# Kernel optimization log

Hardware: AMD Instinct MI355X
Metric: run time of the kernel (lower is better)

## Reference

```python
import math
import jax, jax.numpy as jnp
from jax import lax

D_MODEL = 1024
BATCH = 4
SEQ = 8192
DEPTH = 1
DEC_BATCH = 8
DEC_SEQ = 32
PAST_LEN = 4096

CHUNK = 64
GDN_HEADS = 4
GDN_DK = 128
GDN_DV = 128
GDN_CONV = 4
DIFF_HEADS = 4
DIFF_DH = 64
DIFF_DV = 2 * DIFF_DH
ROPE_THETA = 10000.0
Q_BLOCK = 128
D_FF = 2816
FFN_CONV = 3
LN_EPS = 1e-5
RMS_EPS = 1e-6
NEG_INF = -1e30

GDN_QK = GDN_HEADS * GDN_DK
GDN_V = GDN_HEADS * GDN_DV
GDN_QKV = 2 * GDN_QK + GDN_V
DIFF_QK = DIFF_HEADS * 2 * DIFF_DH
DIFF_V = DIFF_HEADS * DIFF_DV
D_IN = GDN_QKV + GDN_V + 2 * GDN_HEADS + 2 * DIFF_QK + DIFF_V
D_MIX = GDN_V + DIFF_V
DEEPNORM_ALPHA = (2 * DEPTH) ** 0.25
DEEPNORM_BETA = (8 * DEPTH) ** -0.25


def layer_norm(x, g, b):
    xf = x.astype(jnp.float32)
    mu = jnp.mean(xf, -1, keepdims=True)
    var = jnp.mean(jnp.square(xf - mu), -1, keepdims=True)
    return ((xf - mu) * lax.rsqrt(var + LN_EPS) * g + b).astype(x.dtype)


def rms_norm(x, w):
    xf = x.astype(jnp.float32)
    return (xf * lax.rsqrt(jnp.mean(xf * xf, -1, keepdims=True) + RMS_EPS) * w).astype(x.dtype)


def l2norm(x):
    xf = x.astype(jnp.float32)
    return (xf * lax.rsqrt(jnp.sum(xf * xf, -1, keepdims=True) + 1e-6)).astype(x.dtype)


def causal_dwconv(x, buf, w):
    width = w.shape[0]
    T = x.shape[1]
    xp = jnp.concatenate([buf.astype(x.dtype), x], axis=1)
    y = sum(xp[:, j:j + T] * w[j] for j in range(width))
    return y, xp[:, T:]


def rope(x, pos):
    half = DIFF_DH // 2
    inv = ROPE_THETA ** (-jnp.arange(half, dtype=jnp.float32) * (2.0 / DIFF_DH))
    ang = pos.astype(jnp.float32)[:, None] * inv[None, :]
    cos = jnp.cos(ang)[:, None, None, :]
    sin = jnp.sin(ang)[:, None, None, :]
    xf = x.astype(jnp.float32)
    x1, x2 = xf[..., :half], xf[..., half:]
    return jnp.concatenate([x1 * cos - x2 * sin, x2 * cos + x1 * sin], -1).astype(x.dtype)


def gdn_chunked(q, k, v, g, beta, s0, chunk):
    f32 = jnp.float32
    B, T, H, Dk = q.shape
    Dv = v.shape[-1]
    N = T // chunk

    def split(t):
        t = t.astype(f32).reshape(B, N, chunk, H, *t.shape[3:])
        return jnp.moveaxis(t, (1, 3), (0, 2))

    qc = split(q) * (Dk ** -0.5)
    kc = split(k)
    vc = split(v)
    bc = split(beta)
    gc = jnp.cumsum(split(g), axis=-1)
    idx = jnp.arange(chunk)
    incl = idx[:, None] >= idx[None, :]
    decay = jnp.exp(jnp.where(incl, gc[..., :, None] - gc[..., None, :], -jnp.inf))
    kb = kc * bc[..., None]
    a_low = jnp.where(idx[:, None] > idx[None, :],
                      jnp.einsum('nbhid,nbhjd->nbhij', kb, kc) * decay, 0.0)
    eye = jnp.eye(chunk, dtype=f32)
    t_inv = lax.linalg.triangular_solve(eye + a_low, jnp.broadcast_to(eye, a_low.shape),
                                        left_side=True, lower=True, unit_diagonal=True)
    u = t_inv @ (vc * bc[..., None])
    w = t_inv @ (kb * jnp.exp(gc)[..., None])
    qk = jnp.einsum('nbhid,nbhjd->nbhij', qc, kc) * decay

    def step(S, xs):
        q_i, k_i, u_i, w_i, g_i, qk_i = xs
        v_new = u_i - w_i @ S
        o_i = (q_i * jnp.exp(g_i)[..., None]) @ S + qk_i @ v_new
        g_last = g_i[..., -1:]
        S = S * jnp.exp(g_last)[..., None] + jnp.einsum(
            'bhcd,bhce->bhde', k_i * jnp.exp(g_last - g_i)[..., None], v_new)
        return S, o_i

    S, o = lax.scan(step, s0.astype(f32), (qc, kc, u, w, gc, qk))
    o = jnp.moveaxis(o, (0, 2), (1, 3)).reshape(B, T, H, Dv)
    return o.astype(v.dtype), S.astype(s0.dtype)


def diff_attention(q, k, v, q_pos, k_pos, lam):
    B, Tq = q.shape[:2]
    nqb = max(Tq // Q_BLOCK, 1)
    bq = Tq // nqb
    qb = jnp.moveaxis(q.reshape(B, nqb, bq, *q.shape[2:]), 1, 0)
    pb = q_pos.reshape(nqb, bq)
    k_chunk = k_pos // CHUNK
    scale = DIFF_DH ** -0.5

    def block(args):
        qi, pi = args
        mask = k_chunk[None, :] <= (pi // CHUNK)[:, None]
        s = jnp.einsum('bqhmd,bkhmd->bhmqk', qi, k).astype(jnp.float32) * scale
        p = jax.nn.softmax(jnp.where(mask, s, NEG_INF), axis=-1)
        a = p[:, :, 0] - lam * p[:, :, 1]
        return jnp.einsum('bhqk,bkhd->bqhd', a.astype(v.dtype), v)

    o = lax.map(block, (qb, pb))
    return jnp.moveaxis(o, 0, 1).reshape(B, Tq, *o.shape[3:])


def trunk_layer(x, pos, k_past, v_past, s0, conv_qkv_buf, conv_ffn_buf, p, lam_init):
    f32 = jnp.float32
    B, T, _ = x.shape
    h = x @ p["w_in"]
    o1 = GDN_QKV
    o2 = o1 + GDN_V
    o3 = o2 + GDN_HEADS
    o4 = o3 + GDN_HEADS
    o5 = o4 + DIFF_QK
    o6 = o5 + DIFF_QK
    qkv_a, gate_a, a_a, b_a = h[..., :o1], h[..., o1:o2], h[..., o2:o3], h[..., o3:o4]
    q_b, k_b, v_b = h[..., o4:o5], h[..., o5:o6], h[..., o6:]

    qkv_c, new_conv_qkv = causal_dwconv(qkv_a, conv_qkv_buf, p["gdn_conv_w"])
    qkv_c = jax.nn.silu(qkv_c)
    qa = l2norm(qkv_c[..., :GDN_QK].reshape(B, T, GDN_HEADS, GDN_DK))
    ka = l2norm(qkv_c[..., GDN_QK:2 * GDN_QK].reshape(B, T, GDN_HEADS, GDN_DK))
    va = qkv_c[..., 2 * GDN_QK:].reshape(B, T, GDN_HEADS, GDN_DV)
    g = -jnp.exp(p["gdn_a_log"].astype(f32)) * jax.nn.softplus(
        a_a.astype(f32) + p["gdn_dt_bias"].astype(f32))
    beta = jax.nn.sigmoid(b_a.astype(f32))
    chunk = CHUNK if T % CHUNK == 0 else T
    oa, s_new = gdn_chunked(qa, ka, va, g, beta, s0, chunk)
    oa = rms_norm(oa, p["gdn_norm_w"]) * jax.nn.silu(gate_a.reshape(B, T, GDN_HEADS, GDN_DV))

    qd = rope(q_b.reshape(B, T, DIFF_HEADS, 2, DIFF_DH), pos)
    kd = rope(k_b.reshape(B, T, DIFF_HEADS, 2, DIFF_DH), pos)
    vd = v_b.reshape(B, T, DIFF_HEADS, DIFF_DV)
    new_k = kd.reshape(B, T, DIFF_HEADS, 2 * DIFF_DH)
    if k_past is None:
        k_all, v_all, k_pos = kd, vd, pos
    else:
        past = k_past.shape[1]
        k_all = jnp.concatenate(
            [k_past.reshape(B, past, DIFF_HEADS, 2, DIFF_DH).astype(kd.dtype), kd], axis=1)
        v_all = jnp.concatenate([v_past.astype(vd.dtype), vd], axis=1)
        k_pos = jnp.concatenate([jnp.arange(past, dtype=pos.dtype), pos])
    lv = p["diff_lambda"].astype(f32)
    lam = jnp.exp(jnp.sum(lv[0] * lv[1])) - jnp.exp(jnp.sum(lv[2] * lv[3])) + lam_init
    ob = diff_attention(qd, k_all, v_all, pos, k_pos, lam)
    ob = rms_norm(ob, p["diff_subln_w"]) * (1.0 - lam_init)

    mix = jnp.concatenate([oa.reshape(B, T, GDN_V), ob.reshape(B, T, DIFF_V).astype(oa.dtype)],
                          axis=-1) @ p["w_o"]
    x = layer_norm(DEEPNORM_ALPHA * x + mix, p["ln1_g"], p["ln1_b"])

    u, new_conv_ffn = causal_dwconv(x @ p["w_up"], conv_ffn_buf, p["ffn_conv_w"])
    u = u + p["ffn_conv_b"]
    y = (jax.nn.silu(u[..., :D_FF]) * u[..., D_FF:]) @ p["w_down"]
    x = layer_norm(DEEPNORM_ALPHA * x + y, p["ln2_g"], p["ln2_b"])
    return x, new_k, vd, s_new, new_conv_qkv, new_conv_ffn


def setup_inputs(seed: int = 0) -> dict:
    key = jax.random.key(seed)
    ks = jax.random.split(key, 26)
    f32 = jnp.float32

    def nrm(k, shape, s):
        return jax.random.normal(k, shape, f32) * s

    L = DEPTH
    dt = jnp.exp(jax.random.uniform(ks[10], (L, GDN_HEADS), f32, math.log(1e-3), math.log(1e-1)))
    return {
        "x_prompt": nrm(ks[0], (BATCH, SEQ, D_MODEL), 1.0),
        "x_sample": nrm(ks[1], (DEC_BATCH, DEC_SEQ, D_MODEL), 1.0),
        "cache_k": nrm(ks[2], (L, DEC_BATCH, PAST_LEN, DIFF_HEADS, 2 * DIFF_DH), 1.0),
        "cache_v": nrm(ks[3], (L, DEC_BATCH, PAST_LEN, DIFF_HEADS, DIFF_DV), 1.0),
        "state_gdn": nrm(ks[4], (L, DEC_BATCH, GDN_HEADS, GDN_DK, GDN_DV), 0.5),
        "state_conv_qkv": nrm(ks[5], (L, DEC_BATCH, GDN_CONV - 1, GDN_QKV), 1.0),
        "state_conv_ffn": nrm(ks[6], (L, DEC_BATCH, FFN_CONV - 1, 2 * D_FF), 1.0),
        "w_in": nrm(ks[7], (L, D_MODEL, D_IN), D_MODEL ** -0.5),
        "gdn_conv_w": nrm(ks[8], (L, GDN_CONV, GDN_QKV), GDN_CONV ** -0.5),
        "gdn_a_log": jnp.log(jax.random.uniform(ks[9], (L, GDN_HEADS), f32, 1.0, 16.0)),
        "gdn_dt_bias": dt + jnp.log(-jnp.expm1(-dt)),
        "gdn_norm_w": 1.0 + nrm(ks[11], (L, GDN_DV), 0.02),
        "diff_lambda": nrm(ks[12], (L, 4, DIFF_DH), 0.1),
        "diff_subln_w": 1.0 + nrm(ks[13], (L, DIFF_DV), 0.02),
        "w_o": nrm(ks[14], (L, D_MIX, D_MODEL), D_MIX ** -0.5 * DEEPNORM_BETA),
        "ln1_g": 1.0 + nrm(ks[15], (L, D_MODEL), 0.02),
        "ln1_b": nrm(ks[16], (L, D_MODEL), 0.02),
        "w_up": nrm(ks[17], (L, D_MODEL, 2 * D_FF), D_MODEL ** -0.5),
        "ffn_conv_w": nrm(ks[18], (L, FFN_CONV, 2 * D_FF), FFN_CONV ** -0.5),
        "ffn_conv_b": nrm(ks[19], (L, 2 * D_FF), 0.02),
        "w_down": nrm(ks[20], (L, D_FF, D_MODEL), D_FF ** -0.5 * DEEPNORM_BETA),
        "ln2_g": 1.0 + nrm(ks[21], (L, D_MODEL), 0.02),
        "ln2_b": nrm(ks[22], (L, D_MODEL), 0.02),
    }


def reference(x_prompt, x_sample, cache_k, cache_v, state_gdn, state_conv_qkv, state_conv_ffn,
              w_in, gdn_conv_w, gdn_a_log, gdn_dt_bias, gdn_norm_w, diff_lambda, diff_subln_w,
              w_o, ln1_g, ln1_b, w_up, ffn_conv_w, ffn_conv_b, w_down, ln2_g, ln2_b):
    Bp, Tp, _ = x_prompt.shape
    Ts = x_sample.shape[1]
    past = cache_k.shape[2]
    pos_p = jnp.arange(Tp, dtype=jnp.int32)
    pos_s = past + jnp.arange(Ts, dtype=jnp.int32)
    xp, xs = x_prompt, x_sample
    outs_p, outs_s = [], []
    for l in range(DEPTH):
        p = {"w_in": w_in[l], "gdn_conv_w": gdn_conv_w[l], "gdn_a_log": gdn_a_log[l],
             "gdn_dt_bias": gdn_dt_bias[l], "gdn_norm_w": gdn_norm_w[l],
             "diff_lambda": diff_lambda[l], "diff_subln_w": diff_subln_w[l], "w_o": w_o[l],
             "ln1_g": ln1_g[l], "ln1_b": ln1_b[l], "w_up": w_up[l], "ffn_conv_w": ffn_conv_w[l],
             "ffn_conv_b": ffn_conv_b[l], "w_down": w_down[l], "ln2_g": ln2_g[l], "ln2_b": ln2_b[l]}
        lam_init = 0.8 - 0.6 * math.exp(-0.3 * l)
        s0_p = jnp.zeros((Bp, GDN_HEADS, GDN_DK, GDN_DV), jnp.float32)
        cq0_p = jnp.zeros((Bp, GDN_CONV - 1, GDN_QKV), xp.dtype)
        cf0_p = jnp.zeros((Bp, FFN_CONV - 1, 2 * D_FF), xp.dtype)
        xp, kp, vp, sp, cqp, cfp = trunk_layer(xp, pos_p, None, None, s0_p, cq0_p, cf0_p, p, lam_init)
        xs, ksn, vsn, ssn, cqs, cfs = trunk_layer(xs, pos_s, cache_k[l], cache_v[l], state_gdn[l],
                                                  state_conv_qkv[l], state_conv_ffn[l], p, lam_init)
        outs_p.append((kp, vp, sp, cqp, cfp))
        outs_s.append((ksn, vsn, ssn, cqs, cfs))

    def stk(outs, i):
        return jnp.stack([o[i] for o in outs])
# ... rest of the reference not shown
```

## Files before the change

kernel.hip:

```cpp
#include <hip/hip_runtime.h>
#include <hip/hip_cooperative_groups.h>
#include <cstdio>
namespace cg = cooperative_groups;
#ifndef GREP_WHICH
#define GREP_WHICH 0
#endif
#ifndef AREP
#define AREP 1
#endif
#ifndef SREP
#define SREP 1
#endif

typedef unsigned short bf16_t;
typedef short bf16x8 __attribute__((ext_vector_type(8)));
typedef short s16x4 __attribute__((ext_vector_type(4)));
typedef float f32x4 __attribute__((ext_vector_type(4)));
typedef float f32x16 __attribute__((ext_vector_type(16)));
typedef unsigned u32x4 __attribute__((ext_vector_type(4)));
typedef unsigned u32x2 __attribute__((ext_vector_type(2)));
#define DI __device__ __forceinline__

constexpr int D = 1024, TP = 8192, BP = 4, MP = BP * TP, BS = 8, TS = 32, MS = BS * TS, M = MP + MS, PAST = 4096;
constexpr int DIN = 3592, NH1 = 3584, DFF = 2816, NUP = 2 * DFF;
// ... 178 lines not shown
                const int c = c0 + u * nb * 512;
                st[u] = 0;
                if (c < nchunk) {
                    const int col8 = c & 63, r = c >> 6, b = r / TKS, pp = r % TKS;
                    dsto[u] = ((size_t)MP + (size_t)b * TKS + pp) * 512 + col8 * 8;
                    if (pp < PAST) { const float* sp = p.cache_k + ((size_t)(b * PAST + pp) * 512 + col8 * 8); v0[u] = *(const f32x4*)sp; v1[u] = *(const f32x4*)(sp + 4); st[u] = 1; }
                    else if (pp >= PAST + TS) st[u] = 2;
                }
            }
#pragma unroll
            for (int u = 0; u < 4; ++u) {
                if (st[u] == 1) { u32x4 o; o.x = pk2(v0[u].x, v0[u].y); o.y = pk2(v0[u].z, v0[u].w); o.z = pk2(v1[u].x, v1[u].y); o.w = pk2(v1[u].z, v1[u].w); *(u32x4*)(KALL + dsto[u]) = o; }
                else if (st[u] == 2) *(u32x4*)(KALL + dsto[u]) = (u32x4){0u, 0u, 0u, 0u};
            }
        }
    }
    {
        bf16_t* VTS = (bf16_t*)(ws + WS_R6) + VT_S_OFF;
        bf16_t* t = (bf16_t*)dyn_smem;
        f32x4 cvv[4];
        auto ldv = [&](int it, f32x4 (&v)[4]) {
            const int blk = it % 65, bh = it / 65, b = bh >> 2, h = bh & 3;
            if (blk < 64) {
#pragma unroll
                for (int i = 0; i < 4; ++i) { const int id = tid + 512 * i, key = id >> 5, c4 = id & 31;
                    v[i] = *(const f32x4*)(p.cache_v + ((size_t)(b * PAST + blk * 64 + key) * 512 + h * 128 + c4 * 4)); }
            }
        };
        if (bid < BS * 4 * 65) ldv(bid, cvv);
        for (int it = bid; it < BS * 4 * 65; it += nb) {
            const int blk = it % 65, bh = it / 65;
            f32x4 nvv[4];
            if (it + nb < BS * 4 * 65) ldv(it + nb, nvv);
            if (blk < 64) {
                __syncthreads();
#pragma unroll
                for (int i = 0; i < 4; ++i) {
                    const int id = tid + 512 * i, key = id >> 5, c4 = id & 31;
                    const f32x4 v = cvv[i];
                    bf16_t* d = t + key * 130 + c4 * 4;
                    *(unsigned*)d = pk2(v.x, v.y); *(unsigned*)(d + 2) = pk2(v.z, v.w);
                }
                __syncthreads();
                const int dv = tid >> 2, part = tid & 3;
                unsigned o[8];
#pragma unroll
                for (int i = 0; i < 8; ++i) { const int k0 = part * 16 + 2 * i; o[i] = (unsigned)t[k0 * 130 + dv] | ((unsigned)t[(k0 + 1) * 130 + dv] << 16); }
                bf16_t* dst = VTS + ((size_t)(bh * 128 + dv) * TKS + blk * 64 + part * 16);
                *(u32x4*)dst = (u32x4){o[0], o[1], o[2], o[3]}; *(u32x4*)(dst + 8) = (u32x4){o[4], o[5], o[6], o[7]};
            } else {
                if (tid < 128) { bf16_t* dst = VTS + ((size_t)(bh * 128 + tid) * TKS + PAST + TS);
#pragma unroll
                    for (int i = 0; i < 4; ++i) *(u32x4*)(dst + 8 * i) = (u32x4){0u, 0u, 0u, 0u}; }
            }
#pragma unroll
            for (int i = 0; i < 4; ++i) cvv[i] = nvv[i];
        }
        __syncthreads();
    }
}

constexpr int BM = 256, BK = 64, HALF = 128, NXCD = 8, WGM = 8, HT = HALF * BK;
DI void stage_rc(int b, int& R, int& C) {
    const int st = b / 1024, sb = b % 1024, swz = sb ^ (((sb >> 9) & 1) << 5);
    R = (st >> 1) * 16 + swz / 64; C = (st & 1) * 32 + (swz % 64) / 2;
}
DI int lds_byte(int r, int c) {
    const int st = (r >> 4) * 2 + (c >> 5), rr = r & 15, cc = c & 31, ob = rr * 64 + cc * 2;
    return st * 1024 + (ob ^ (((ob >> 9) & 1) << 5));
}

#define SHM ((bf16_t*)dyn_smem)
#define SA(b, h) (SHM + ((b) * 2 + (h)) * HT)
#define SB(b, h) (SHM + (4 + (b) * 2 + (h)) * HT)
#define STAGE(P, BASE, br, kt) do { const bf16_t* _gb = (BASE) + ((long)(br) * K + (long)(kt) * BK); \
      __builtin_amdgcn_global_load_lds((const unsigned*)(_gb + so0), (unsigned*)((char*)(P) + wlds), 16, 0, 0); \
      __builtin_amdgcn_global_load_lds((const unsigned*)(_gb + 64 * K + so0), (unsigned*)((char*)(P) + wlds + 8192), 16, 0, 0); } while (0)
#define LDA(dst, b, h) for (int m = 0; m < 4; ++m) for (int k = 0; k < 2; ++k) \
    dst[m][k] = *reinterpret_cast<const bf16x8*>((char*)SA(b, h) + lds_byte(wr * 64 + m * 16 + fr, k * 32 + fq * 8))
#define LDB(dst, b, h) for (int n = 0; n < 2; ++n) for (int k = 0; k < 2; ++k) \
    dst[n][k] = *reinterpret_cast<const bf16x8*>((char*)SB(b, h) + lds_byte(wc * 32 + n * 16 + fr, k * 32 + fq * 8))
#define MMA(ai, bj, At, Bt_) do { __builtin_amdgcn_s_setprio(1); \
    for (int m = 0; m < 4; ++m) for (int n = 0; n < 2; ++n) for (int k = 0; k < 2; ++k) \
      acc[ai][bj][m][n] = __builtin_amdgcn_mfma_f32_16x16x32_bf16(At[m][k], Bt_[n][k], acc[ai][bj][m][n], 0, 0, 0); \
    __builtin_amdgcn_s_setprio(0); } while (0)
#define WAIT_V(n) asm volatile("s_waitcnt vmcnt(" #n ")" ::: "memory")
#define WAIT_L(n) asm volatile("s_waitcnt lgkmcnt(" #n ")" ::: "memory")
#define BAR __builtin_amdgcn_s_barrier()
#define SCHED __builtin_amdgcn_sched_barrier(0)

template <int K> DI void gemm_tile(const bf16_t* __restrict__ A, const bf16_t* __restrict__ Bt, const int brow, const int bcol, f32x4 (&acc)[2][2][4][2]) {
    const int wid = threadIdx.x >> 6, lane = threadIdx.x & 63, wr = wid >> 2, wc = wid & 3, fr = lane & 15, fq = lane >> 4;
    unsigned so0;
    { int _r, _c; stage_rc(threadIdx.x * 16, _r, _c); so0 = (unsigned)(_r * K + _c); }
    const int wlds = __builtin_amdgcn_readfirstlane((int)(threadIdx.x >> 6) << 10);
#pragma unroll
    for (int a = 0; a < 2; ++a)
#pragma unroll
        for (int b = 0; b < 2; ++b)
#pragma unroll
            for (int m = 0; m < 4; ++m)
#pragma unroll
                for (int n = 0; n < 2; ++n) acc[a][b][m][n] = (f32x4){0.f, 0.f, 0.f, 0.f};
    bf16x8 At[4][2], B0[2][2], B1[2][2];
    constexpr int nt = K / BK;
    STAGE(SB(0, 0), Bt, bcol, 0); STAGE(SA(0, 0), A, brow, 0);
    STAGE(SB(0, 1), Bt, bcol + HALF, 0); STAGE(SA(0, 1), A, brow + HALF, 0);
    if (wr == 1) BAR;
    WAIT_V(4); BAR;
    STAGE(SB(1, 0), Bt, bcol, 1); STAGE(SA(1, 0), A, brow, 1); STAGE(SB(1, 1), Bt, bcol + HALF, 1);
    WAIT_V(6); BAR;
    for (int t = 0; t < nt - 2; t += 2) {
        LDB(B0, 0, 0); SCHED; LDA(At, 0, 0); STAGE(SA(1, 1), A, brow + HALF, t + 1);
        WAIT_L(8); BAR; WAIT_L(0); MMA(0, 0, At, B0); BAR; SCHED;
        LDB(B1, 0, 1); STAGE(SB(0, 0), Bt, bcol, t + 2);
        BAR; WAIT_L(0); MMA(0, 1, At, B1); BAR;
        LDA(At, 0, 1); STAGE(SA(0, 0), A, brow, t + 2);
        BAR; WAIT_L(0); MMA(1, 0, At, B0); BAR; SCHED;
        STAGE(SB(0, 1), Bt, bcol + HALF, t + 2);
        WAIT_V(6); BAR; MMA(1, 1, At, B1); BAR;
        LDB(B0, 1, 0); SCHED; LDA(At, 1, 0); STAGE(SA(0, 1), A, brow + HALF, t + 2);
        WAIT_L(8); BAR; WAIT_L(0); MMA(0, 0, At, B0); BAR; SCHED;
        LDB(B1, 1, 1); STAGE(SB(1, 0), Bt, bcol, t + 3);
        BAR; WAIT_L(0); MMA(0, 1, At, B1); BAR;
        LDA(At, 1, 1); STAGE(SA(1, 0), A, brow, t + 3);
        BAR; WAIT_L(0); MMA(1, 0, At, B0); BAR; SCHED;
        STAGE(SB(1, 1), Bt, bcol + HALF, t + 3);
        WAIT_V(6); BAR; MMA(1, 1, At, B1); BAR;
    }
    { LDB(B0, 0, 0); LDA(At, 0, 0); STAGE(SA(1, 1), A, brow + HALF, nt - 1);
      BAR; WAIT_L(0); MMA(0, 0, At, B0); BAR;
      LDB(B1, 0, 1); BAR; WAIT_L(0); MMA(0, 1, At, B1); BAR;
      LDA(At, 0, 1); WAIT_V(4); BAR; WAIT_L(0); MMA(1, 0, At, B0); MMA(1, 1, At, B1); BAR; }
    { LDB(B0, 1, 0); LDA(At, 1, 0); WAIT_V(2); BAR; WAIT_L(0); MMA(0, 0, At, B0); BAR;
      LDB(B1, 1, 1); WAIT_V(0); BAR; WAIT_L(0); MMA(0, 1, At, B1); BAR;
      LDA(At, 1, 1); BAR; WAIT_L(0); MMA(1, 0, At, B0); MMA(1, 1, At, B1); BAR; }
    if (wr == 0) BAR;
}

DI void tile_of(int L, int nM, int nN, int& pm, int& pn) {
    const int nwg = nM * nN; int wgid = L;
    { const int q = nwg / NXCD, r = nwg % NXCD, xcd = wgid % NXCD, off = wgid / NXCD; wgid = (xcd < r ? xcd * (q + 1) : r * (q + 1) + (xcd - r) * q) + off; }
    const int nig = WGM * nN, gid = wgid / nig, fm = gid * WGM, gsz = min(nM - fm, WGM);
    pm = fm + ((wgid % nig) % gsz); pn = (wgid % nig) / gsz;
}

constexpr int CST = 260;
DI void stage_half(const f32x4 (&acc)[2][2][4][2], const int ai) {
    const int tid_ = opaque_tid(), wid = tid_ >> 6, lane = tid_ & 63, wr = wid >> 2, wc = wid & 3, fr = lane & 15, fq = lane >> 4;
    float* base = (float*)dyn_smem + (wr * 64 + fq * 4) * CST + wc * 32 + fr;
#pragma unroll
    for (int m = 0; m < 4; ++m)
#pragma unroll
        for (int j = 0; j < 4; ++j)
#pragma unroll
            for (int bj = 0; bj < 2; ++bj)
#pragma unroll
                for (int n = 0; n < 2; ++n) base[(m * 16 + j) * CST + bj * 128 + n * 16] = ai == 0 ? acc[0][bj][m][n][j] : acc[1][bj][m][n][j];
}
#define CT ((const float*)dyn_smem)

DI void epi_in_half(const Params& p, int pm, int pn, int ai) {
    unsigned char* ws = p.ws;
    const int tid = opaque_tid(), brow = pm * BM + ai * 128, bcol = pn * BM;
    const bool samp = pm == 128;
    if (pn < 8) {
        bf16_t* dst = pn < 6 ? (bf16_t*)(ws + WS_R2) : (bf16_t*)(ws + WS_R3);
        const int ld = pn < 6 ? 1536 : 512, c0 = pn < 6 ? bcol : bcol - 1536;
#pragma unroll 4
        for (int i = 0; i < 16; ++i) {
            const int id = tid + 512 * i, r = id >> 6, c4 = (id & 63) * 4, row = brow + r;
            const f32x4 v = *(const f32x4*)(CT + r * CST + c4);
            u32x2 o; o.x = pk2(v.x, v.y); o.y = pk2(v.z, v.w);
            *(u32x2*)(dst + (size_t)row * ld + c0 + c4) = o;
            if (pn < 6) {
                if (!samp) { const int t = row & (TP - 1); if (t >= TP - 3) *(f32x4*)(p.out + O_CQP + (size_t)((row >> 13) * 3 + t - (TP - 3)) * 1536 + c0 + c4) = v; }
                else { const int rr = row - MP, t = rr & 31; if (t >= TS - 3) *(f32x4*)(p.out + O_CQS + (size_t)((rr >> 5) * 3 + t - (TS - 3)) * 1536 + c0 + c4) = v; }
            }
        }
        return;
    }
    if (pn < 12) {
        const bool isq = pn < 10;
        const float* rope = (const float*)(ws + WS_ROPE);
        bf16_t* QB = (bf16_t*)(ws + WS_R4); bf16_t* KALL = (bf16_t*)(ws + WS_R5);
        const float qs = 0.125f * 1.4426950408889634f;
#pragma unroll 2
        for (int i = 0; i < 8; ++i) {
            const int id = tid + 512 * i, r = id >> 5, q = id & 31, hl = q >> 4, map = (q >> 3) & 1, d4 = (q & 7) * 4, row = brow + r;
            const int cl = hl * 128 + map * 64 + d4, col = ((pn & 1) * 2 + hl) * 128 + map * 64 + d4;
            const f32x4 x1 = *(const f32x4*)(CT + r * CST + cl), x2 = *(const f32x4*)(CT + r * CST + cl + 32);
            int pos; size_t krow; float* kout;
            if (!samp) { pos = row & (TP - 1); krow = row; kout = p.out + O_KP + (size_t)row * 512; }
            else { const int rr = row - MP; pos = PAST + (rr & 31); krow = (size_t)MP + (size_t)(rr >> 5) * TKS + pos; kout = p.out + O_KS + (size_t)rr * 512; }
            const f32x4 t0 = *(const f32x4*)(rope + (size_t)(pos * 32 + d4) * 2), t1 = *(const f32x4*)(rope + (size_t)(pos * 32 + d4) * 2 + 4);
            const f32x4 cs = (f32x4){t0.x, t0.z, t1.x, t1.z}, sn = (f32x4){t0.y, t0.w, t1.y, t1.w};
            const f32x4 y1 = x1 * cs - x2 * sn, y2 = x2 * cs + x1 * sn;
            if (isq) {
                u32x2 o1, o2; o1.x = pk2(y1.x * qs, y1.y * qs); o1.y = pk2(y1.z * qs, y1.w * qs); o2.x = pk2(y2.x * qs, y2.y * qs); o2.y = pk2(y2.z * qs, y2.w * qs);
                *(u32x2*)(QB + (size_t)row * 512 + col) = o1; *(u32x2*)(QB + (size_t)row * 512 + col + 32) = o2;
            } else {
                *(f32x4*)(kout + col) = y1; *(f32x4*)(kout + col + 32) = y2;
                u32x2 o1, o2; o1.x = pk2(y1.x, y1.y); o1.y = pk2(y1.z, y1.w); o2.x = pk2(y2.x, y2.y); o2.y = pk2(y2.z, y2.w);
                *(u32x2*)(KALL + krow * 512 + col) = o1; *(u32x2*)(KALL + krow * 512 + col + 32) = o2;
            }
        }
        return;
    }
    {
        bf16_t* VT = (bf16_t*)(ws + WS_R6);
#pragma unroll 4
        for (int i = 0; i < 16; ++i) {
            const int id = tid + 512 * i, r = id >> 6, c4 = (id & 63) * 4, row = brow + r, col = (pn & 1) * 256 + c4;
            const f32x4 v = *(const f32x4*)(CT + r * CST + c4);
            float* vout = samp ? p.out + O_VS + (size_t)(row - MP) * 512 + col : p.out + O_VP + (size_t)row * 512 + col;
            *(f32x4*)vout = v;
        }
#pragma unroll 1
        for (int i = 0; i < 2; ++i) {
            const int id = tid + 512 * i, rg = id >> 6, c4 = (id & 63) * 4, row0 = brow + rg * 8;
            f32x4 v[8];
#pragma unroll
            for (int e = 0; e < 8; ++e) v[e] = *(const f32x4*)(CT + (rg * 8 + e) * CST + c4);
#pragma unroll
            for (int e = 0; e < 4; ++e) {
                const int colg = (pn & 1) * 256 + c4 + e, head = colg >> 7, dv = colg & 127;
                u32x4 o; o.x = pk2(v[0][e], v[1][e]); o.y = pk2(v[2][e], v[3][e]); o.z = pk2(v[4][e], v[5][e]); o.w = pk2(v[6][e], v[7][e]);
                bf16_t* d;
                if (samp) { const int rr = row0 - MP; d = VT + VT_S_OFF + ((size_t)(((rr >> 5) * 4 + head) * 128 + dv) * TKS + PAST + (rr & 31)); }
                else d = VT + ((size_t)(((row0 >> 13) * 4 + head) * 128 + dv) * TP + (row0 & (TP - 1)));
                *(u32x4*)d = o;
            }
        }
    }
}

template <int WHICH> DI void epi_res_half(const Params& p, int pm, int pn, int ai) {
    const int tid = opaque_tid(), brow = pm * BM + ai * 128, bcol = pn * BM;
    bf16_t* dst = (bf16_t*)(p.ws + (WHICH == 0 ? WS_R1 : WS_R2));
    const bf16_t* X1B = (const bf16_t*)(p.ws + WS_R3);
#pragma unroll 4
    for (int i = 0; i < 16; ++i) {
        const int id = tid + 512 * i, r = id >> 6, c4 = (id & 63) * 4, row = brow + r;
        const f32x4 v = *(const f32x4*)(CT + r * CST + c4);
        f32x4 x;
        if (WHICH == 0) x = *(const f32x4*)(xrow_ptr(p, row) + bcol + c4);
        else { const u32x2 xb = *(const u32x2*)(X1B + (size_t)row * D + bcol + c4); x = (f32x4){bflo(xb.x), bfhi(xb.x), bflo(xb.y), bfhi(xb.y)}; }
        const f32x4 o = x * ALPHA + v;
        u32x2 q; q.x = pk2(o.x, o.y); q.y = pk2(o.z, o.w);
        *(u32x2*)(dst + (size_t)row * D + bcol + c4) = q;
    }
}

constexpr int UST = 264;
DI void epi_up(const Params& p, const f32x4 (&acc)[2][2][4][2], int pm, int pn) {
    unsigned char* ws = p.ws;
    bf16_t* U = (bf16_t*)dyn_smem;
    float* BND = (float*)(ws + WS_R5);
    const bool samp = pm == 128;
    const int brow = pm * BM, tid = opaque_tid();
    {
        const int wid = tid >> 6, lane = tid & 63, wr = wid >> 2, wc = wid & 3, fr = lane & 15, fq = lane >> 4;
        bf16_t* base = U + (wr * 64 + fq * 4) * UST + wc * 32 + fr;
#pragma unroll
        for (int ai = 0; ai < 2; ++ai)
#pragma unroll
            for (int m = 0; m < 4; ++m)
#pragma unroll
                for (int j = 0; j < 4; ++j)
#pragma unroll
                    for (int bj = 0; bj < 2; ++bj)
#pragma unroll
                        for (int n = 0; n < 2; ++n) base[(ai * 128 + m * 16 + j) * UST + bj * 128 + n * 16] = f2bf(acc[ai][bj][m][n][j]);
    }
    __syncthreads();
    {
        const int nb = samp ? 32 * 256 : 4 * 256;
        for (int id = tid; id < nb; id += 512) {
            const int cl = id & 255, q = id >> 8;
            const int oc = (cl >> 7) * DFF + 128 * pn + (cl & 127);
            int rr, bslot, u;
            if (!samp) { bslot = q; rr = q < 2 ? q : 252 + q; u = pm; }
            else { bslot = q & 3; rr = (q >> 2) * 32 + (bslot < 2 ? bslot : 28 + bslot); u = 128 + (q >> 2); }
            const float v = bf2f(U[rr * UST + cl]);
            BND[((size_t)u * 4 + bslot) * NUP + oc] = v;
            if (bslot >= 2) {
                if (samp) p.out[O_CFS + (size_t)((q >> 2) * 2 + bslot - 2) * NUP + oc] = v;
                else if ((pm & 31) == 31) p.out[O_CFP + (size_t)((pm >> 5) * 2 + bslot - 2) * NUP + oc] = v;
            }
        }
    }
    {
        const int cp = tid & 63, rs = tid >> 6, c = 2 * cp, cg_ = 128 * pn + c, cv_ = DFF + 128 * pn + c;
        const f32x2 wg0 = *(const f32x2*)(p.ffn_conv_w + cg_), wg1 = *(const f32x2*)(p.ffn_conv_w + NUP + cg_), wg2 = *(const f32x2*)(p.ffn_conv_w + 2 * NUP + cg_), bg = *(const f32x2*)(p.ffn_conv_b + cg_);
        const f32x2 wv0 = *(const f32x2*)(p.ffn_conv_w + cv_), wv1 = *(const f32x2*)(p.ffn_conv_w + NUP + cv_), wv2 = *(const f32x2*)(p.ffn_conv_w + 2 * NUP + cv_), bv = *(const f32x2*)(p.ffn_conv_b + cv_);
        bf16_t* GT = (bf16_t*)(ws + WS_R1);
        const int r0 = rs * 32;
        f32x2 g1 = {0.f, 0.f}, g2 = {0.f, 0.f}, v1 = {0.f, 0.f}, v2 = {0.f, 0.f};
        if (r0 >= 2) {
            const unsigned a0 = *(const unsigned*)(U + (r0 - 2) * UST + c), a1 = *(const unsigned*)(U + (r0 - 1) * UST + c);
            const unsigned b0 = *(const unsigned*)(U + (r0 - 2) * UST + 128 + c), b1 = *(const unsigned*)(U + (r0 - 1) * UST + 128 + c);
            g1 = (f32x2){bflo(a0), bfhi(a0)}; g2 = (f32x2){bflo(a1), bfhi(a1)}; v1 = (f32x2){bflo(b0), bfhi(b0)}; v2 = (f32x2){bflo(b1), bfhi(b1)};
        }
#pragma unroll 4
        for (int r = r0; r < r0 + 32; ++r) {
            const unsigned ga = *(const unsigned*)(U + r * UST + c), va = *(const unsigned*)(U + r * UST + 128 + c);
            const f32x2 g3 = {bflo(ga), bfhi(ga)}, v3 = {bflo(va), bfhi(va)};
            if (r >= 2) {
                const f32x2 cg2 = wg0 * g1 + wg1 * g2 + wg2 * g3 + bg, cv2 = wv0 * v1 + wv1 * v2 + wv2 * v3 + bv;
                *(unsigned*)(GT + (size_t)(brow + r) * DFF + 128 * pn + c) = pk2(silu(cg2.x) * cv2.x, silu(cg2.y) * cv2.y);
            }
            g1 = g2; g2 = g3; v1 = v2; v2 = v3;
        }
    }
}

template <int K> DI void skinny_gemm(const bf16_t* __restrict__ A, const bf16_t* __restrict__ Bt, float* __restrict__ C, const int N) {
    const int tid = opaque_tid(), lane = tid & 63, w = __builtin_amdgcn_readfirstlane(tid >> 6), fr = lane & 15, fq = lane >> 4;
    float* red = (float*)dyn_smem;
    constexpr int KW = K / 8, NKS = KW / 32;
    const int ntile = 8 * (N / 32);
    for (int t = blockIdx.x; t < ntile; t += gridDim.x) {
        const int rm = t & 7, cn = t >> 3;
        const bf16_t* ap = A + (size_t)(32 * rm + fr) * K + w * KW + 8 * fq;
        const bf16_t* bp = Bt + (size_t)(32 * cn + fr) * K + w * KW + 8 * fq;
        f32x4 acc[2][2];
#pragma unroll
        for (int i = 0; i < 2; ++i)
#pragma unroll
            for (int j = 0; j < 2; ++j) acc[i][j] = (f32x4){0.f, 0.f, 0.f, 0.f};
#pragma unroll 4
        for (int ks = 0; ks < NKS; ++ks) {
            const bf16x8 a0 = *(const bf16x8*)(ap + ks * 32), a1 = *(const bf16x8*)(ap + (size_t)16 * K + ks * 32);
            const bf16x8 b0 = *(const bf16x8*)(bp + ks * 32), b1 = *(const bf16x8*)(bp + (size_t)16 * K + ks * 32);
            acc[0][0] = __builtin_amdgcn_mfma_f32_16x16x32_bf16(a0, b0, acc[0][0], 0, 0, 0);
            acc[0][1] = __builtin_amdgcn_mfma_f32_16x16x32_bf16(a0, b1, acc[0][1], 0, 0, 0);
            acc[1][0] = __builtin_amdgcn_mfma_f32_16x16x32_bf16(a1, b0, acc[1][0], 0, 0, 0);
            acc[1][1] = __builtin_amdgcn_mfma_f32_16x16x32_bf16(a1, b1, acc[1][1], 0, 0, 0);
        }
        __syncthreads();
#pragma unroll
        for (int i = 0; i < 2; ++i)
#pragma unroll
            for (int j = 0; j < 2; ++j)
#pragma unroll
                for (int e = 0; e < 4; ++e) red[(w * 32 + 16 * i + 4 * fq + e) * 33 + 16 * j + fr] = acc[i][j][e];
        __syncthreads();
#pragma unroll
        for (int o2 = 0; o2 < 2; ++o2) {
            const int o = tid + 512 * o2, r = o >> 5, c = o & 31;
            float sum = 0.f;
#pragma unroll
            for (int ww = 0; ww < 8; ++ww) sum += red[(ww * 32 + r) * 33 + c];
            C[(size_t)(32 * rm + r) * N + 32 * cn + c] = sum;
        }
    }
    __syncthreads();
}

template <int WHICH> DI void gemm_phase(const Params& p) {
    unsigned char* ws = p.ws;
    const bf16_t* A; const bf16_t* Bt; int N; constexpr int K = WHICH == 4 ? DFF : D; float* CS;
    if (WHICH == 1) { A = (const bf16_t*)(ws + WS_R1); Bt = (const bf16_t*)(ws + WS_WIN); N = NH1; CS = (float*)(ws + WS_CS1); }
    else if (WHICH == 2) { A = (const bf16_t*)(ws + WS_R2); Bt = (const bf16_t*)(ws + WS_WO); N = D; CS = (float*)(ws + WS_CS2); }
    else if (WHICH == 3) { A = (const bf16_t*)(ws + WS_R3); Bt = (const bf16_t*)(ws + WS_WUP); N = NUP; CS = (float*)(ws + WS_CS3); }
    else { A = (const bf16_t*)(ws + WS_R1); Bt = (const bf16_t*)(ws + WS_WDN); N = D; CS = (float*)(ws + WS_CS4); }
    skinny_gemm<K>(A + (size_t)MP * K, Bt, CS, N);
    const int nM = MP / BM, nN = N / BM, ntile = nM * nN;
    for (int L0 = blockIdx.x; L0 < ntile * (WHICH == GREP_WHICH ? 2 : 1); L0 += gridDim.x) {
        const int L = L0 % ntile;
        int pm, pn; tile_of(L, nM, nN, pm, pn);
        f32x4 acc[2][2][4][2];
        gemm_tile<K>(A, Bt, pm * BM, pn * BM, acc);
        if (WHICH == 3) epi_up(p, acc, pm, pn);
        else {
#pragma unroll
            for (int ai = 0; ai < 2; ++ai) {
                stage_half(acc, ai);
                __syncthreads();
                if (WHICH == 1) epi_in_half(p, pm, pn, ai);
                else if (WHICH == 2) epi_res_half<0>(p, pm, pn, ai);
                else epi_res_half<1>(p, pm, pn, ai);
                __syncthreads();
            }
        }
        __syncthreads();
    }
}

template <int WHICH> DI void ln_phase(const Params& p) {
    const int lane = threadIdx.x & 63, wave = threadIdx.x >> 6;
    const float* g = WHICH == 0 ? p.ln1_g : p.ln2_g; const float* b = WHICH == 0 ? p.ln1_b : p.ln2_b;
    bf16_t* X1B = (bf16_t*)(p.ws + WS_R3);
    const bf16_t* PRE = (const bf16_t*)(p.ws + (WHICH == 0 ? WS_R1 : WS_R2));
    f32x4 gv[4], bv[4];
#pragma unroll
    for (int j = 0; j < 4; ++j) { gv[j] = *(const f32x4*)(g + lane * 4 + 256 * j); bv[j] = *(const f32x4*)(b + lane * 4 + 256 * j); }
    for (int row = blockIdx.x * 8 + wave; row < M; row += gridDim.x * 8) {
        f32x4 v[4]; float s = 0.f;
        if (row < MP) {
#pragma unroll
            for (int j = 0; j < 4; ++j) { const u32x2 q = *(const u32x2*)(PRE + (size_t)row * D + lane * 4 + 256 * j); v[j] = (f32x4){bflo(q.x), bfhi(q.x), bflo(q.y), bfhi(q.y)}; }
        } else {
            const float* cs = (const float*)(p.ws + (WHICH == 0 ? WS_CS2 : WS_CS4)) + (size_t)(row - MP) * D;
#pragma unroll
            for (int j = 0; j < 4; ++j) {
                f32x4 rs;
                if (WHICH == 0) rs = *(const f32x4*)(p.x_s + (size_t)(row - MP) * D + lane * 4 + 256 * j);
                else { const u32x2 q = *(const u32x2*)(X1B + (size_t)row * D + lane * 4 + 256 * j); rs = (f32x4){bflo(q.x), bfhi(q.x), bflo(q.y), bfhi(q.y)}; }
                v[j] = rs * ALPHA + *(const f32x4*)(cs + lane * 4 + 256 * j);
            }
        }
#pragma unroll
        for (int j = 0; j < 4; ++j) s += (v[j].x + v[j].y) + (v[j].z + v[j].w);
        const float mean = wave_sum(s) * (1.f / D); float s2 = 0.f;
#pragma unroll
        for (int j = 0; j < 4; ++j) { v[j] = v[j] - mean; s2 += (v[j].x * v[j].x + v[j].y * v[j].y) + (v[j].z * v[j].z + v[j].w * v[j].w); }
        const float rstd = rsqrtf(wave_sum(s2) * (1.f / D) + 1e-5f);
#pragma unroll
        for (int j = 0; j < 4; ++j) {
            const f32x4 o = v[j] * rstd * gv[j] + bv[j];
            if (WHICH == 0) { u32x2 q; q.x = pk2(o.x, o.y); q.y = pk2(o.z, o.w); *(u32x2*)(X1B + (size_t)row * D + lane * 4 + 256 * j) = q; }
            else *(f32x4*)(p.out + O_Y + (size_t)row * D + lane * 4 + 256 * j) = o;
        }
    }
}

DI void fixup_phase(const Params& p) {
    const float* BND = (const float*)(p.ws + WS_R5);
    bf16_t* GT = (bf16_t*)(p.ws + WS_R1);
    {
        const float* CS3 = (const float*)(p.ws + WS_CS3);
        for (int idx = blockIdx.x * 512 + threadIdx.x; idx < MS * DFF; idx += gridDim.x * 512) {
            const int c = idx % DFF, r = idx / DFF, b = r >> 5, t = r & 31, ng = (c >> 7) * 256 + (c & 127), nv = ng + 128;
            float g[3], v[3];
#pragma unroll
            for (int k = 0; k < 3; ++k) {
                const int tt = t - 2 + k;
                if (tt >= 0) { g[k] = CS3[(size_t)(b * 32 + tt) * NUP + ng]; v[k] = CS3[(size_t)(b * 32 + tt) * NUP + nv]; }
                else { g[k] = p.state_cf[(size_t)(b * 2 + 2 + tt) * NUP + c]; v[k] = p.state_cf[(size_t)(b * 2 + 2 + tt) * NUP + DFF + c]; }
            }
            const float cg2 = p.ffn_conv_w[c] * g[0] + p.ffn_conv_w[NUP + c] * g[1] + p.ffn_conv_w[2 * NUP + c] * g[2] + p.ffn_conv_b[c];
            const float cv2 = p.ffn_conv_w[DFF + c] * v[0] + p.ffn_conv_w[NUP + DFF + c] * v[1] + p.ffn_conv_w[2 * NUP + DFF + c] * v[2] + p.ffn_conv_b[DFF + c];
            GT[((size_t)MP + r) * DFF + c] = f2bf(silu(cg2) * cv2);
            if (t >= 30) { p.out[O_CFS + (size_t)(b * 2 + t - 30) * NUP + c] = g[2]; p.out[O_CFS + (size_t)(b * 2 + t - 30) * NUP + DFF + c] = v[2]; }
        }
    }
    const int total = 128 * 2 * DFF;
    for (int idx = blockIdx.x * 512 + threadIdx.x; idx < total; idx += gridDim.x * 512) {
        const int c = idx % DFF, q = idx / DFF, r = q & 1, u = q >> 1;
        const float* cur = BND + (size_t)u * 4 * NUP;
        float pg[2], pv[2];
        if (u < 128) {
            if ((u & 31) == 0) { pg[0] = pg[1] = pv[0] = pv[1] = 0.f; }
            else { const float* pr = BND + (size_t)(u - 1) * 4 * NUP; pg[0] = pr[2 * NUP + c]; pg[1] = pr[3 * NUP + c]; pv[0] = pr[2 * NUP + DFF + c]; pv[1] = pr[3 * NUP + DFF + c]; }
        } else { const float* st = p.state_cf + (size_t)(u - 128) * 2 * NUP; pg[0] = st[c]; pg[1] = st[NUP + c]; pv[0] = st[DFF + c]; pv[1] = st[NUP + DFF + c]; }
        const float cg0 = cur[c], cg1 = cur[NUP + c], cv0 = cur[DFF + c], cv1 = cur[NUP + DFF + c];
        const float wg0 = p.ffn_conv_w[c], wg1 = p.ffn_conv_w[NUP + c], wg2 = p.ffn_conv_w[2 * NUP + c], bg = p.ffn_conv_b[c];
        const float wv0 = p.ffn_conv_w[DFF + c], wv1 = p.ffn_conv_w[NUP + DFF + c], wv2 = p.ffn_conv_w[2 * NUP + DFF + c], bv = p.ffn_conv_b[DFF + c];
        float g, v;
        if (r == 0) { g = wg0 * pg[0] + wg1 * pg[1] + wg2 * cg0 + bg; v = wv0 * pv[0] + wv1 * pv[1] + wv2 * cv0 + bv; }
        else { g = wg0 * pg[1] + wg1 * cg0 + wg2 * cg1 + bg; v = wv0 * pv[1] + wv1 * cv0 + wv2 * cv1 + bv; }
        const size_t row = u < 128 ? (size_t)u * 256 + r : (size_t)MP + (size_t)(u - 128) * 32 + r;
        GT[row * DFF + c] = f2bf(silu(g) * v);
    }
}

#define MFMA16(a, b, c) __builtin_amdgcn_mfma_f32_16x16x32_bf16((a), (b), (c), 0, 0, 0)
#define MFMA32(a, b, c) __builtin_amdgcn_mfma_f32_32x32x16_bf16((a), (b), (c), 0, 0, 0)
DI bf16x8 pack8(const f32x4 a, const f32x4 b) { u32x4 o; o.x = pk2(a.x, a.y); o.y = pk2(a.z, a.w); o.z = pk2(b.x, b.y); o.w = pk2(b.z, b.w); return __builtin_bit_cast(bf16x8, o); }
constexpr float GSCALE = 0.08838834764831845f;
constexpr int QST = 132, AST = 68, NST = 136, QKST = 72;
constexpr int L_QKV = 0, L_AM = 3 * 64 * QST * 4, L_KN = L_AM + 64 * AST * 4, L_QN = L_KN + 64 * NST * 2, L_GC = L_QN + 64 * NST * 2;
constexpr int L_QKS = 0, L_WS = 64 * QKST * 2;
static_assert(L_GC + 1024 <= LDS_BYTES, "gdn prep LDS");

DI void gdn_conv_weights(const Params& p, const int h, float (&cw)[3][4]) {
#pragma unroll
    for (int k = 0; k < 3; ++k) {
        const int task = threadIdx.x + 512 * k, col = task % 384, part = col >> 7, cc = col & 127, gcol = part * 512 + h * 128 + cc;
#pragma unroll
        for (int j = 0; j < 4; ++j) cw[k][j] = p.gdn_conv_w[j * 1536 + gcol];
    }
}
DI void gdn_prep_item(const Params& p, const int item, const float (&cw)[3][4]) {
    unsigned char* ws = p.ws;
    float* QKVf = (float*)(dyn_smem + L_QKV); float* AM = (float*)(dyn_smem + L_AM);
    bf16_t* KN = (bf16_t*)(dyn_smem + L_KN); bf16_t* QN = (bf16_t*)(dyn_smem + L_QN);
    float* GC = (float*)(dyn_smem + L_GC); float* BETA = GC + 64; float* EG = GC + 128; float* ED = GC + 192;
    bf16_t* QKS = (bf16_t*)(dyn_smem + L_QKS); bf16_t* WSI = (bf16_t*)(dyn_smem + L_WS);
    const bf16_t* HQKV = (const bf16_t*)(ws + WS_R2);
    const float* AB = (const float*)(ws + WS_AB);
    float* DL = (float*)(ws + WS_DL);
        const int tid = opaque_tid(), lane = tid & 63, wave = __builtin_amdgcn_readfirstlane(tid >> 6), fr = lane & 15, fq = lane >> 4;
        int h, b, c, row0, valid; bool samp;
        if (item < 2048) { h = item & 3; c = (item >> 2) & 127; b = item >> 9; row0 = b * TP + c * 64; valid = 64; samp = false; }
        else { const int j = item - 2048; h = j & 3; b = j >> 2; c = 0; row0 = MP + b * TS; valid = TS; samp = true; }
        unsigned char* ip = ws + WS_R1 + (size_t)item * ITEM_B;
        __syncthreads();
        {
            bf16_t* RAW = (bf16_t*)(dyn_smem + L_AM);
#pragma unroll
            for (int i = 0; i < 7; ++i) {
                const int id = tid + 512 * i;
                if (id < 67 * 48) {
                    const int rw = id / 48, ch = id % 48, part = ch >> 4, c8 = (ch & 15) * 8, gcol = part * 512 + h * 128 + c8, t = rw - 3;
// ... 748 lines not shown
```

Baseline: 1.989 ms.

## Transpose MFMA operands for vector epilogue stores and prefetch epilogue/LN loads

Swaps the A/B operands of the MFMA so each lane holds four consecutive columns of the output tile, which lets the accumulator staging to LDS use 128-bit (or packed bf16) vector stores instead of scalar ones. The in-projection epilogue now batch-loads rotary tables ahead of use, the residual epilogue batches eight residual loads before consuming them, and the LayerNorm phase software-prefetches the next row while normalizing the current one. All of these aim to cut LDS store count and expose more memory-level parallelism, at the cost of higher register pressure.

```diff
diff --git a/kernel.hip b/kernel.hip
--- a/kernel.hip
+++ b/kernel.hip
@@ -284,7 +284,7 @@
     dst[n][k] = *reinterpret_cast<const bf16x8*>((char*)SB(b, h) + lds_byte(wc * 32 + n * 16 + fr, k * 32 + fq * 8))
 #define MMA(ai, bj, At, Bt_) do { __builtin_amdgcn_s_setprio(1); \
     for (int m = 0; m < 4; ++m) for (int n = 0; n < 2; ++n) for (int k = 0; k < 2; ++k) \
-      acc[ai][bj][m][n] = __builtin_amdgcn_mfma_f32_16x16x32_bf16(At[m][k], Bt_[n][k], acc[ai][bj][m][n], 0, 0, 0); \
+      acc[ai][bj][m][n] = __builtin_amdgcn_mfma_f32_16x16x32_bf16(Bt_[n][k], At[m][k], acc[ai][bj][m][n], 0, 0, 0); \
     __builtin_amdgcn_s_setprio(0); } while (0)
 #define WAIT_V(n) asm volatile("s_waitcnt vmcnt(" #n ")" ::: "memory")
 #define WAIT_L(n) asm volatile("s_waitcnt lgkmcnt(" #n ")" ::: "memory")
@@ -350,15 +350,13 @@
 constexpr int CST = 260;
 DI void stage_half(const f32x4 (&acc)[2][2][4][2], const int ai) {
     const int tid_ = opaque_tid(), wid = tid_ >> 6, lane = tid_ & 63, wr = wid >> 2, wc = wid & 3, fr = lane & 15, fq = lane >> 4;
-    float* base = (float*)dyn_smem + (wr * 64 + fq * 4) * CST + wc * 32 + fr;
+    float* base = (float*)dyn_smem + (wr * 64 + fr) * CST + wc * 32 + 4 * fq;
 #pragma unroll
     for (int m = 0; m < 4; ++m)
 #pragma unroll
-        for (int j = 0; j < 4; ++j)
-#pragma unroll
-            for (int bj = 0; bj < 2; ++bj)
-#pragma unroll
-                for (int n = 0; n < 2; ++n) base[(m * 16 + j) * CST + bj * 128 + n * 16] = ai == 0 ? acc[0][bj][m][n][j] : acc[1][bj][m][n][j];
+        for (int bj = 0; bj < 2; ++bj)
+#pragma unroll
+            for (int n = 0; n < 2; ++n) *(f32x4*)(base + (m * 16) * CST + bj * 128 + n * 16) = ai == 0 ? acc[0][bj][m][n] : acc[1][bj][m][n];
 }
 #define CT ((const float*)dyn_smem)
 
@@ -387,7 +385,14 @@
         const float* rope = (const float*)(ws + WS_ROPE);
         bf16_t* QB = (bf16_t*)(ws + WS_R4); bf16_t* KALL = (bf16_t*)(ws + WS_R5);
         const float qs = 0.125f * 1.4426950408889634f;
-#pragma unroll 2
+        f32x4 rt0[8], rt1[8];
+#pragma unroll
+        for (int i = 0; i < 8; ++i) {
+            const int id = tid + 512 * i, r = id >> 5, q = id & 31, d4 = (q & 7) * 4, row = brow + r;
+            const int pos = samp ? PAST + ((row - MP) & 31) : (row & (TP - 1));
+            rt0[i] = *(const f32x4*)(rope + (size_t)(pos * 32 + d4) * 2); rt1[i] = *(const f32x4*)(rope + (size_t)(pos * 32 + d4) * 2 + 4);
+        }
+#pragma unroll
         for (int i = 0; i < 8; ++i) {
             const int id = tid + 512 * i, r = id >> 5, q = id & 31, hl = q >> 4, map = (q >> 3) & 1, d4 = (q & 7) * 4, row = brow + r;
             const int cl = hl * 128 + map * 64 + d4, col = ((pn & 1) * 2 + hl) * 128 + map * 64 + d4;
@@ -395,7 +400,7 @@
             int pos; size_t krow; float* kout;
             if (!samp) { pos = row & (TP - 1); krow = row; kout = p.out + O_KP + (size_t)row * 512; }
             else { const int rr = row - MP; pos = PAST + (rr & 31); krow = (size_t)MP + (size_t)(rr >> 5) * TKS + pos; kout = p.out + O_KS + (size_t)rr * 512; }
-            const f32x4 t0 = *(const f32x4*)(rope + (size_t)(pos * 32 + d4) * 2), t1 = *(const f32x4*)(rope + (size_t)(pos * 32 + d4) * 2 + 4);
+            const f32x4 t0 = rt0[i], t1 = rt1[i];
             const f32x4 cs = (f32x4){t0.x, t0.z, t1.x, t1.z}, sn = (f32x4){t0.y, t0.w, t1.y, t1.w};
             const f32x4 y1 = x1 * cs - x2 * sn, y2 = x2 * cs + x1 * sn;
             if (isq) {
@@ -441,16 +446,23 @@
     const int tid = opaque_tid(), brow = pm * BM + ai * 128, bcol = pn * BM;
     bf16_t* dst = (bf16_t*)(p.ws + (WHICH == 0 ? WS_R1 : WS_R2));
     const bf16_t* X1B = (const bf16_t*)(p.ws + WS_R3);
-#pragma unroll 4
-    for (int i = 0; i < 16; ++i) {
-        const int id = tid + 512 * i, r = id >> 6, c4 = (id & 63) * 4, row = brow + r;
-        const f32x4 v = *(const f32x4*)(CT + r * CST + c4);
-        f32x4 x;
-        if (WHICH == 0) x = *(const f32x4*)(xrow_ptr(p, row) + bcol + c4);
-        else { const u32x2 xb = *(const u32x2*)(X1B + (size_t)row * D + bcol + c4); x = (f32x4){bflo(xb.x), bfhi(xb.x), bflo(xb.y), bfhi(xb.y)}; }
-        const f32x4 o = x * ALPHA + v;
-        u32x2 q; q.x = pk2(o.x, o.y); q.y = pk2(o.z, o.w);
-        *(u32x2*)(dst + (size_t)row * D + bcol + c4) = q;
+#pragma unroll 1
+    for (int i0 = 0; i0 < 16; i0 += 8) {
+        f32x4 x[8];
+#pragma unroll
+        for (int i = 0; i < 8; ++i) {
+            const int id = tid + 512 * (i0 + i), r = id >> 6, c4 = (id & 63) * 4, row = brow + r;
+            if (WHICH == 0) x[i] = *(const f32x4*)(xrow_ptr(p, row) + bcol + c4);
+            else { const u32x2 xb = *(const u32x2*)(X1B + (size_t)row * D + bcol + c4); x[i] = (f32x4){bflo(xb.x), bfhi(xb.x), bflo(xb.y), bfhi(xb.y)}; }
+        }
+#pragma unroll
+        for (int i = 0; i < 8; ++i) {
+            const int id = tid + 512 * (i0 + i), r = id >> 6, c4 = (id & 63) * 4, row = brow + r;
+            const f32x4 v = *(const f32x4*)(CT + r * CST + c4);
+            const f32x4 o = x[i] * ALPHA + v;
+            u32x2 q; q.x = pk2(o.x, o.y); q.y = pk2(o.z, o.w);
+            *(u32x2*)(dst + (size_t)row * D + bcol + c4) = q;
+        }
     }
 }
 
@@ -463,17 +475,19 @@
     const int brow = pm * BM, tid = opaque_tid();
     {
         const int wid = tid >> 6, lane = tid & 63, wr = wid >> 2, wc = wid & 3, fr = lane & 15, fq = lane >> 4;
-        bf16_t* base = U + (wr * 64 + fq * 4) * UST + wc * 32 + fr;
+        bf16_t* base = U + (wr * 64 + fr) * UST + wc * 32 + 4 * fq;
 #pragma unroll
         for (int ai = 0; ai < 2; ++ai)
 #pragma unroll
             for (int m = 0; m < 4; ++m)
 #pragma unroll
-                for (int j = 0; j < 4; ++j)
-#pragma unroll
-                    for (int bj = 0; bj < 2; ++bj)
-#pragma unroll
-                        for (int n = 0; n < 2; ++n) base[(ai * 128 + m * 16 + j) * UST + bj * 128 + n * 16] = f2bf(acc[ai][bj][m][n][j]);
+                for (int bj = 0; bj < 2; ++bj)
+#pragma unroll
+                    for (int n = 0; n < 2; ++n) {
+                        const f32x4 v = acc[ai][bj][m][n];
+                        u32x2 q; q.x = pk2(v.x, v.y); q.y = pk2(v.z, v.w);
+                        *(u32x2*)(base + (ai * 128 + m * 16) * UST + bj * 128 + n * 16) = q;
+                    }
     }
     __syncthreads();
     {
@@ -598,8 +612,7 @@
     f32x4 gv[4], bv[4];
 #pragma unroll
     for (int j = 0; j < 4; ++j) { gv[j] = *(const f32x4*)(g + lane * 4 + 256 * j); bv[j] = *(const f32x4*)(b + lane * 4 + 256 * j); }
-    for (int row = blockIdx.x * 8 + wave; row < M; row += gridDim.x * 8) {
-        f32x4 v[4]; float s = 0.f;
+    auto ld_row = [&](int row, f32x4 (&v)[4]) {
         if (row < MP) {
 #pragma unroll
             for (int j = 0; j < 4; ++j) { const u32x2 q = *(const u32x2*)(PRE + (size_t)row * D + lane * 4 + 256 * j); v[j] = (f32x4){bflo(q.x), bfhi(q.x), bflo(q.y), bfhi(q.y)}; }
@@ -613,6 +626,14 @@
                 v[j] = rs * ALPHA + *(const f32x4*)(cs + lane * 4 + 256 * j);
             }
         }
+    };
+    f32x4 v[4];
+    if (blockIdx.x * 8 + wave < M) ld_row(blockIdx.x * 8 + wave, v);
+    for (int row = blockIdx.x * 8 + wave; row < M; row += gridDim.x * 8) {
+        f32x4 vn[4];
+        const bool more = row + (int)gridDim.x * 8 < M;
+        if (more) ld_row(row + gridDim.x * 8, vn);
+        float s = 0.f;
 #pragma unroll
         for (int j = 0; j < 4; ++j) s += (v[j].x + v[j].y) + (v[j].z + v[j].w);
         const float mean = wave_sum(s) * (1.f / D); float s2 = 0.f;
@@ -624,6 +645,10 @@
             const f32x4 o = v[j] * rstd * gv[j] + bv[j];
             if (WHICH == 0) { u32x2 q; q.x = pk2(o.x, o.y); q.y = pk2(o.z, o.w); *(u32x2*)(X1B + (size_t)row * D + lane * 4 + 256 * j) = q; }
             else *(f32x4*)(p.out + O_Y + (size_t)row * D + lane * 4 + 256 * j) = o;
+        }
+        if (more) {
+#pragma unroll
+            for (int j = 0; j < 4; ++j) v[j] = vn[j];
         }
     }
 }
```

Result: faster. 1.929 ms (-3.0%).
